# Performance work log

Hardware: AMD Instinct MI355X
Metric: run time of the kernel (lower is better)

Reference implementation:

```python
"""One inference step of a hybrid diffusion / flow-matching backbone (DEPTH = 4 layers).

Layer pattern: even layers = multi-head latent attention (MLA, group A) and chunked gMLP spatial gating
(group B) as parallel head groups behind one combined input projection and one output projection;
odd layers = multi-scale centred pooling mixer (C). Every layer is followed by a squared-ReLU MLP.
Every sub-layer: RMSNorm -> adaLN (shift, scale) -> mixer -> adaLN gate -> residual add. Final RMSNorm.
Context tokens are modulated by c_ctx and read only context; latent tokens are modulated by c and,
in MLA, attend in one softmax to all latent keys plus all cached context keys.

Inputs:
  x_prompt  (BATCH, SEQ, D_MODEL)            context tokens of new requests (group i)
  x_sample  (DEC_BATCH, DEC_SEQ, D_MODEL)    noisy latent tokens on a GRID_W-wide grid (group ii)
  cache_ckv (DEC_BATCH, N_AB, PAST_LEN, KV_LORA_RANK)  cached normalised compressed KV latent per MLA layer
  cache_kpe (DEC_BATCH, N_AB, PAST_LEN, QK_ROPE_DIM)   cached decoupled rotary key (no position) per MLA layer
  c (DEC_BATCH, D_MODEL), c_ctx (D_MODEL,), then weights.
Outputs tuple:
  y_prompt (BATCH, SEQ, D_MODEL), y_sample (DEC_BATCH, DEC_SEQ, D_MODEL),
  new_ckv (BATCH, N_AB, SEQ, KV_LORA_RANK), new_kpe (BATCH, N_AB, SEQ, QK_ROPE_DIM)
"""
import jax, jax.numpy as jnp
from jax import lax

D_MODEL = 1024
BATCH = 32
SEQ = 256
DEPTH = 4
DEC_BATCH = 4
DEC_SEQ = 4096
PAST_LEN = 512

GRID_W = 64
N_AB = (DEPTH + 1) // 2
N_C = DEPTH // 2
MLA_HEADS = 8
QK_NOPE_DIM = 64
QK_ROPE_DIM = 32
V_HEAD_DIM = 64
Q_LORA_RANK = 384
KV_LORA_RANK = 256
ROPE_BASE = 10000.0
ROPE_AXIS_DIM = QK_ROPE_DIM // 2
Q_BLOCK = 128
ATTN_SCALE = (QK_NOPE_DIM + QK_ROPE_DIM) ** -0.5
GMLP_GROUPS = 8
GMLP_CHUNK = 128
GMLP_WIDTH = D_MODEL // 2
GMLP_GROUP_DIM = GMLP_WIDTH // GMLP_GROUPS
QA_END = Q_LORA_RANK
KVA_END = QA_END + KV_LORA_RANK
KPE_END = KVA_END + QK_ROPE_DIM
IN_AB = KPE_END + 2 * GMLP_WIDTH
MIX_AB = MLA_HEADS * V_HEAD_DIM + GMLP_WIDTH
POOL_WINDOWS = (2, 4, 8, 16)
POOL_GROUP_DIM = D_MODEL // len(POOL_WINDOWS)
D_FF = 4 * D_MODEL
N_MOD = 6
EPS = 1e-6


def rms_norm(x, g):
    x32 = x.astype(jnp.float32)
    y = x32 * lax.rsqrt(jnp.mean(x32 * x32, axis=-1, keepdims=True) + EPS)
    return (y * g.astype(jnp.float32)).astype(x.dtype)


def axial_angles(n_tokens):
    rows = n_tokens // GRID_W
    row = jnp.repeat(jnp.arange(rows), GRID_W).astype(jnp.float32)
    col = jnp.tile(jnp.arange(GRID_W), rows).astype(jnp.float32)
    inv = ROPE_BASE ** (-jnp.arange(0, ROPE_AXIS_DIM, 2, dtype=jnp.float32) / ROPE_AXIS_DIM)
    return jnp.stack([row[:, None] * inv, col[:, None] * inv], axis=1)


def apply_axial_rope(x, ang):
    B, T, H, _ = x.shape
    F = QK_ROPE_DIM // 4
    xr = x.reshape(B, T, H, 2, 2, F)
    x1, x2 = xr[..., 0, :], xr[..., 1, :]
    cos = jnp.cos(ang)[:, None].astype(x.dtype)
    sin = jnp.sin(ang)[:, None].astype(x.dtype)
    out = jnp.stack([x1 * cos - x2 * sin, x2 * cos + x1 * sin], axis=-2)
    return out.reshape(x.shape)


def mla_attention(q_nope, q_pe, k_nope, k_pe, v):
    B, T, H, _ = q_nope.shape
    nb = T // Q_BLOCK
    qn = q_nope.reshape(B, nb, Q_BLOCK, H, QK_NOPE_DIM).swapaxes(0, 1)
    qp = q_pe.reshape(B, nb, Q_BLOCK, H, QK_ROPE_DIM).swapaxes(0, 1)

    def block(args):
        qn_b, qp_b = args
        s = (jnp.einsum('bqhd,bkhd->bhqk', qn_b, k_nope)
             + jnp.einsum('bqhd,bkd->bhqk', qp_b, k_pe))
        p = jax.nn.softmax(s.astype(jnp.float32) * ATTN_SCALE, axis=-1).astype(v.dtype)
        return jnp.einsum('bhqk,bkhd->bqhd', p, v)

    o = lax.map(block, (qn, qp))
    return o.swapaxes(0, 1).reshape(B, T, H * V_HEAD_DIM)


def chunk_gmlp(u, v, v_g, w_s, b_s):
    B, T, _ = v.shape
    vn = rms_norm(v, v_g).reshape(B, T // GMLP_CHUNK, GMLP_CHUNK, GMLP_GROUPS, GMLP_GROUP_DIM)
    s = jnp.einsum('gpq,bnqgc->bnpgc', w_s, vn) + b_s.T[:, :, None]
    return u * s.reshape(B, T, GMLP_WIDTH)


def mixer_ab(h, w_in, q_a_g, kv_a_g, w_q_b, w_kv_b, v_g, w_s, b_s, w_out, ang, ctx_ckv, ctx_kpe):
    B, T, _ = h.shape
    z = h @ w_in
    q_a, kv_a, k_pe = z[..., :QA_END], z[..., QA_END:KVA_END], z[..., KVA_END:KPE_END]
    uv = jax.nn.gelu(z[..., KPE_END:])
    q = (rms_norm(q_a, q_a_g) @ w_q_b).reshape(B, T, MLA_HEADS, QK_NOPE_DIM + QK_ROPE_DIM)
    q_nope, q_pe = q[..., :QK_NOPE_DIM], q[..., QK_NOPE_DIM:]
    c_kv = rms_norm(kv_a, kv_a_g)
    if ang is None:
        keys_ckv, keys_kpe = c_kv, k_pe
    else:
        q_pe = apply_axial_rope(q_pe, ang)
        k_pe_rot = apply_axial_rope(k_pe[:, :, None, :], ang)[:, :, 0, :]
        keys_ckv = jnp.concatenate([ctx_ckv, c_kv], axis=1)
        keys_kpe = jnp.concatenate([ctx_kpe, k_pe_rot], axis=1)
    L = keys_ckv.shape[1]
    kv = (keys_ckv @ w_kv_b).reshape(B, L, MLA_HEADS, QK_NOPE_DIM + V_HEAD_DIM)
    k_nope, v = kv[..., :QK_NOPE_DIM], kv[..., QK_NOPE_DIM:]
    attn = mla_attention(q_nope, q_pe, k_nope, keys_kpe, v)
    gm = chunk_gmlp(uv[..., :GMLP_WIDTH], uv[..., GMLP_WIDTH:], v_g, w_s, b_s)
    out = jnp.concatenate([attn, gm], axis=-1) @ w_out
    return out, c_kv, k_pe


def pool_mixer(h, w_pool, scale):
    B, T, _ = h.shape
    h32 = h.astype(jnp.float32)
    cs = jnp.concatenate([jnp.zeros_like(h32[:, :1]), jnp.cumsum(h32, axis=1)], axis=1)
    t = jnp.arange(T)
    outs = []
    for gi, w in enumerate(POOL_WINDOWS):
        sl = slice(gi * POOL_GROUP_DIM, (gi + 1) * POOL_GROUP_DIM)
        start = jnp.clip(t - w // 2, 0, T)
        end = jnp.clip(t + w // 2, 0, T)
        cnt = (end - start).astype(jnp.float32)[None, :, None]
        mean = (cs[:, end, sl] - cs[:, start, sl]) / cnt
        outs.append((mean - h32[..., sl]).astype(h.dtype) @ w_pool[gi])
    return jnp.concatenate(outs, axis=-1) * scale


def squared_relu_mlp(h, w1, w2):
    a = jax.nn.relu(h @ w1)
    return (a * a) @ w2


def trunk(x, cond, ang, ctx_ckv, ctx_kpe, w_mod, b_mod, norm1_g, norm2_g, w_in_ab, q_a_g, kv_a_g,
          w_q_b, w_kv_b, gmlp_v_g, w_spatial, b_spatial, w_out_ab, w_pool, pool_scale,
          w_ff1, w_ff2, final_g):
    ckv_list, kpe_list = [], []
    for l in range(DEPTH):
        mod = (jax.nn.silu(cond) @ w_mod[l] + b_mod[l]).reshape(-1, 1, N_MOD * D_MODEL)
        sh1, sc1, g1, sh2, sc2, g2 = jnp.split(mod, N_MOD, axis=-1)
        h = rms_norm(x, norm1_g[l]) * (1 + sc1) + sh1
        if l % 2 == 0:
            i = l // 2
            c_ckv = None if ang is None else ctx_ckv[:, i]
            c_kpe = None if ang is None else ctx_kpe[:, i]
            mix, ckv, kpe = mixer_ab(h, w_in_ab[i], q_a_g[i], kv_a_g[i], w_q_b[i], w_kv_b[i],
                                     gmlp_v_g[i], w_spatial[i], b_spatial[i], w_out_ab[i],
                                     ang, c_ckv, c_kpe)
            if ang is None:
                ckv_list.append(ckv)
                kpe_list.append(kpe)
        else:
            mix = pool_mixer(h, w_pool[l // 2], pool_scale[l // 2])
        x = x + g1 * mix
        h = rms_norm(x, norm2_g[l]) * (1 + sc2) + sh2
        x = x + g2 * squared_relu_mlp(h, w_ff1[l], w_ff2[l])
    return rms_norm(x, final_g), ckv_list, kpe_list


def setup_inputs(seed: int = 0) -> dict:
    key = jax.random.key(seed)
    ks = jax.random.split(key, 26)
    f32 = jnp.float32

    def nrm(k, shape, scale):
        return jax.random.normal(k, shape, f32) * scale

    def gain(k, shape):
        return 1.0 + 0.02 * jax.random.normal(k, shape, f32)

    D = D_MODEL
    return {
        'x_prompt': nrm(ks[0], (BATCH, SEQ, D), 1.0),
        'x_sample': nrm(ks[1], (DEC_BATCH, DEC_SEQ, D), 1.0),
        'cache_ckv': nrm(ks[2], (DEC_BATCH, N_AB, PAST_LEN, KV_LORA_RANK), 1.0),
        'cache_kpe': nrm(ks[3], (DEC_BATCH, N_AB, PAST_LEN, QK_ROPE_DIM), 1.0),
        'c': nrm(ks[4], (DEC_BATCH, D), 1.0),
        'c_ctx': nrm(ks[5], (D,), 1.0),
        'w_mod': nrm(ks[6], (DEPTH, D, N_MOD * D), 0.5 * D ** -0.5),
        'b_mod': nrm(ks[7], (DEPTH, N_MOD * D), 0.02),
        'norm1_g': gain(ks[8], (DEPTH, D)),
        'norm2_g': gain(ks[9], (DEPTH, D)),
        'w_in_ab': nrm(ks[10], (N_AB, D, IN_AB), D ** -0.5),
        'q_a_g': gain(ks[11], (N_AB, Q_LORA_RANK)),
        'kv_a_g': gain(ks[12], (N_AB, KV_LORA_RANK)),
        'w_q_b': nrm(ks[13], (N_AB, Q_LORA_RANK, MLA_HEADS * (QK_NOPE_DIM + QK_ROPE_DIM)), Q_LORA_RANK ** -0.5),
        'w_kv_b': nrm(ks[14], (N_AB, KV_LORA_RANK, MLA_HEADS * (QK_NOPE_DIM + V_HEAD_DIM)), KV_LORA_RANK ** -0.5),
        'gmlp_v_g': gain(ks[15], (N_AB, GMLP_WIDTH)),
        'w_spatial': nrm(ks[16], (N_AB, GMLP_GROUPS, GMLP_CHUNK, GMLP_CHUNK), GMLP_CHUNK ** -0.5),
        'b_spatial': gain(ks[17], (N_AB, GMLP_GROUPS, GMLP_CHUNK)),
        'w_out_ab': nrm(ks[18], (N_AB, MIX_AB, D), MIX_AB ** -0.5),
        'w_pool': nrm(ks[19], (N_C, len(POOL_WINDOWS), POOL_GROUP_DIM, POOL_GROUP_DIM), POOL_GROUP_DIM ** -0.5),
        'pool_scale': gain(ks[20], (N_C, D)),
        'w_ff1': nrm(ks[21], (DEPTH, D, D_FF), D ** -0.5),
        'w_ff2': nrm(ks[22], (DEPTH, D_FF, D), D_FF ** -0.5),
        'final_g': gain(ks[23], (D,)),
    }


def reference(x_prompt, x_sample, cache_ckv, cache_kpe, c, c_ctx, w_mod, b_mod, norm1_g, norm2_g,
              w_in_ab, q_a_g, kv_a_g, w_q_b, w_kv_b, gmlp_v_g, w_spatial, b_spatial, w_out_ab,
              w_pool, pool_scale, w_ff1, w_ff2, final_g):
    y_prompt, ckv_list, kpe_list = trunk(
        x_prompt, c_ctx, None, None, None, w_mod, b_mod, norm1_g, norm2_g, w_in_ab, q_a_g, kv_a_g,
        w_q_b, w_kv_b, gmlp_v_g, w_spatial, b_spatial, w_out_ab, w_pool, pool_scale,
        w_ff1, w_ff2, final_g)
    new_ckv = jnp.stack(ckv_list, axis=1)
    new_kpe = jnp.stack(kpe_list, axis=1)
    ang = axial_angles(x_sample.shape[1])
    y_sample, _, _ = trunk(
        x_sample, c, ang, cache_ckv, cache_kpe, w_mod, b_mod, norm1_g, norm2_g, w_in_ab, q_a_g, kv_a_g,
        w_q_b, w_kv_b, gmlp_v_g, w_spatial, b_spatial, w_out_ab, w_pool, pool_scale,
        w_ff1, w_ff2, final_g)
    return (y_prompt, y_sample, new_ckv, new_kpe)
```

## Files before the change

### kernel.hip

```cpp
#include <hip/hip_runtime.h>
#include <hip/hip_cooperative_groups.h>
#include <cstdio>
#include <cstdint>
namespace cg = cooperative_groups;

#ifndef MK_COOP
#define MK_COOP 1
#endif

#define DI __device__ __forceinline__
#define LAS __attribute__((address_space(3)))
typedef unsigned short bf16_t;
typedef short bf16x8 __attribute__((ext_vector_type(8)));
typedef float f32x2 __attribute__((ext_vector_type(2)));
typedef float f32x4 __attribute__((ext_vector_type(4)));
typedef float f32x16 __attribute__((ext_vector_type(16)));
typedef unsigned u32x2 __attribute__((ext_vector_type(2)));
typedef unsigned u32x4 __attribute__((ext_vector_type(4)));
typedef __bf16 bf16x2_t __attribute__((ext_vector_type(2)));

constexpr int D = 1024, T_CTX = 8192, T_LAT = 16384, T = T_CTX + T_LAT;
constexpr int LLAT = 4608, KR = T_CTX + 4 * LLAT;
constexpr int NZ = 1792, FF = 4096;
constexpr int MODW = 6144;
// ... 315 lines not shown
                    const u32x4 c0 = src[0], c1 = src[1], c2 = src[2], c3 = src[3];
                    dst[0] = c0; dst[1] = c1; dst[2] = c2; dst[3] = c3;
                }
            }
        } else if (mode == EM_VT) {
            const int kr0 = u.pn * 256;
            size_t base; int L, l0;
            if (kr0 < T_CTX) { const int b = kr0 >> 8; L = 256; l0 = 0; base = (size_t)b * 8 * 64 * 256; }
            else { const int kk = kr0 - T_CTX, b = kk / LLAT; L = LLAT; l0 = kk - b * LLAT; base = VT_CTX + (size_t)b * 8 * 64 * LLAT; }
#pragma unroll
            for (int ai = 0; ai < 2; ++ai)
#pragma unroll
                for (int m = 0; m < 4; ++m) {
                    const int f = row0 + ai * 128 + m * 16;
#pragma unroll
                    for (int bj = 0; bj < 2; ++bj) {
                        const int l = l0 + wc * 32 + 8 * fq + bj * 128;
                        const f32x4 v0 = acc[ai][bj][m][0], v1 = acc[ai][bj][m][1];
                        u32x4 w; w.x = pk_bf16(v0[0], v0[1]); w.y = pk_bf16(v0[2], v0[3]); w.z = pk_bf16(v1[0], v1[1]); w.w = pk_bf16(v1[2], v1[3]);
                        *(u32x4*)(O + base + (size_t)f * L + l) = w;
                    }
                }
        } else {
            typedef _Float16 h16x8_t __attribute__((ext_vector_type(8)));
            typedef float f32x8_t __attribute__((ext_vector_type(8)));
            _Float16* X = (_Float16*)O;
            const int b = cond_of_row(u.pm * 256);
            const float* gp = gate + (size_t)b * MODW;
#pragma unroll
            for (int bj = 0; bj < 2; ++bj) {
                const int c = col0 + bj * 128;
                f32x4 g0 = *(const f32x4*)(gp + c), g1 = *(const f32x4*)(gp + c + 4);
                if (cscale) { g0 = g0 * *(const f32x4*)(cscale + c); g1 = g1 * *(const f32x4*)(cscale + c + 4); }
                h16x8_t xv[2][4];
#pragma unroll
                for (int ai = 0; ai < 2; ++ai)
#pragma unroll
                    for (int m = 0; m < 4; ++m) {
                        if (ai == 1 && u.mh) continue;
                        const int row = row0 + (u.mh == 2 ? 128 : 0) + ai * 128 + m * 16;
                        xv[ai][m] = *(const h16x8_t*)(X + (size_t)row * D + c);
                    }
#pragma unroll
                for (int ai = 0; ai < 2; ++ai)
#pragma unroll
                    for (int m = 0; m < 4; ++m) {
                        if (ai == 1 && u.mh) continue;
                        const int row = row0 + (u.mh == 2 ? 128 : 0) + ai * 128 + m * 16;
                        const f32x4 a0 = acc[ai][bj][m][0] * g0, a1 = acc[ai][bj][m][1] * g1;
                        f32x8_t xf = __builtin_convertvector(xv[ai][m], f32x8_t);
                        xf[0] += a0[0]; xf[1] += a0[1]; xf[2] += a0[2]; xf[3] += a0[3]; xf[4] += a1[0]; xf[5] += a1[1]; xf[6] += a1[2]; xf[7] += a1[3];
                        *(h16x8_t*)(X + (size_t)row * D + c) = __builtin_convertvector(xf, h16x8_t);
                    }
            }
        }
    }
};

struct TDesc { const float* src; bf16_t* dst; int ld, K, N, perm, tiled; };
DI int tperm(int perm, int n) {
    if (perm == 0) return n;
    if (perm == 1) return n < 672 ? n : (n < 768 ? -1 : n - 96);
    if (perm == 2) { const int h = n / 96, j = n - h * 96; if (j < 64) return n; const int jj = j - 64, a = jj >> 4, r = jj & 15, f = r >> 1, pp = r & 1; return h * 96 + 64 + a * 16 + pp * 8 + f; }
    if (perm == 3) return (n >> 6) * 128 + (n & 63);
    return (n >> 6) * 128 + 64 + (n & 63);
}
DI bool tdesc_find(KP p, int tile, TDesc& d, int& local) {
    int t = tile;
#define TD_TRY(SRC, DST, LD, KK, NN, PERM) { const int cnt = ((KK) / 64) * ((NN) / 32); if (t < cnt) { d.src = (SRC); d.dst = (DST); d.ld = (LD); d.K = (KK); d.N = (NN); d.perm = (PERM) & 15; d.tiled = (PERM) >> 4; local = t; return true; } t -= cnt; }
    for (int i = 0; i < 4; ++i) TD_TRY(p->in[I_WFF1] + (size_t)i * 1024 * FF, (bf16_t*)(p->ws + WS_WFF1) + (size_t)i * FF * 1024, FF, 1024, FF, 0)
    for (int i = 0; i < 4; ++i) TD_TRY(p->in[I_WFF2] + (size_t)i * FF * 1024, (bf16_t*)(p->ws + WS_WFF2) + (size_t)i * 1024 * FF, 1024, FF, 1024, 16)
    for (int i = 0; i < 2; ++i) TD_TRY(p->in[I_WIN] + (size_t)i * 1024 * 1696, (bf16_t*)(p->ws + WS_WIN) + (size_t)i * NZ * 1024, 1696, 1024, NZ, 1)
    for (int i = 0; i < 2; ++i) TD_TRY(p->in[I_WOUT] + (size_t)i * 1024 * 1024, (bf16_t*)(p->ws + WS_WOUT) + (size_t)i * 1024 * 1024, 1024, 1024, 1024, 0)
    for (int i = 0; i < 2; ++i) TD_TRY(p->in[I_WQB] + (size_t)i * 384 * 768, (bf16_t*)(p->ws + WS_WQB) + (size_t)i * 768 * 384, 768, 384, 768, 2)
    for (int i = 0; i < 2; ++i) TD_TRY(p->in[I_WKVB] + (size_t)i * 256 * 1024, (bf16_t*)(p->ws + WS_WK) + (size_t)i * 512 * 256, 1024, 256, 512, 3)
    for (int i = 0; i < 2; ++i) TD_TRY(p->in[I_WKVB] + (size_t)i * 256 * 1024, (bf16_t*)(p->ws + WS_WV) + (size_t)i * 512 * 256, 1024, 256, 512, 4)
    for (int i = 0; i < 8; ++i) TD_TRY(p->in[I_WPOOL] + (size_t)i * 256 * 256, (bf16_t*)(p->ws + WS_WPOOL) + (size_t)i * 256 * 256, 256, 256, 256, 0)
#undef TD_TRY
    return false;
}
constexpr int N_TITEMS = 2 * 896 + 2 * 144 + 2 * 64 + 2 * 64 + 2 * 512 + 8 * 32 + 4 * 2048 + 4 * 2048;
constexpr int N_MODU = 4 * 48;

DI void prologue_phase(int tid_o, int bid_o, KP p, LAS unsigned char* lds) {
    const int tid = tid_o, wid = tid >> 6, lane = tid & 63;
    LAS float* lf = (LAS float*)lds;
    for (int u = bid_o; u < N_MODU; u += gridDim.x) {
        const int l = u / 48, cb = u % 48;
        LAS float* sl = lf;
        LAS float* red = lf + 5120;
        for (int idx = tid; idx < 5120; idx += 512) { const int r = idx >> 10, k = idx & 1023; const float c = r < 4 ? p->in[I_C][r * 1024 + k] : p->in[I_CCTX][k]; sl[idx] = c / (1.f + __expf(-c)); }
        __syncthreads();
        float a[5][2];
#pragma unroll
        for (int r = 0; r < 5; ++r) { a[r][0] = 0.f; a[r][1] = 0.f; }
        const float* wp = p->in[I_WMOD] + ((size_t)l * 1024 + wid * 128) * MODW + cb * 128 + lane * 2;
#pragma unroll 16
        for (int kk = 0; kk < 128; ++kk) {
            const f32x2 wv = __builtin_nontemporal_load((const f32x2*)(wp + (size_t)kk * MODW));
#pragma unroll
            for (int r = 0; r < 5; ++r) { const float s = sl[r * 1024 + wid * 128 + kk]; a[r][0] += s * wv.x; a[r][1] += s * wv.y; }
        }
#pragma unroll
        for (int r = 0; r < 5; ++r) { red[(wid * 5 + r) * 128 + lane * 2] = a[r][0]; red[(wid * 5 + r) * 128 + lane * 2 + 1] = a[r][1]; }
        __syncthreads();
        for (int idx = tid; idx < 640; idx += 512) {
            const int r = idx >> 7, c = idx & 127; float s = p->in[I_BMOD][l * MODW + cb * 128 + c];
#pragma unroll
            for (int w = 0; w < 8; ++w) s += red[(w * 5 + r) * 128 + c];
            ((float*)(p->ws + WS_MOD))[(size_t)(l * 5 + r) * MODW + cb * 128 + c] = s;
        }
        __syncthreads();
    }
    for (int idx = bid_o * 512 + tid; idx < 32768; idx += gridDim.x * 512) {
        const int e0 = idx * 8;
        const f32x4 a = *(const f32x4*)(p->in[I_WSP] + e0), b = *(const f32x4*)(p->in[I_WSP] + e0 + 4);
        u32x4 w; w.x = pk_bf16(a[0], a[1]); w.y = pk_bf16(a[2], a[3]); w.z = pk_bf16(b[0], b[1]); w.w = pk_bf16(b[2], b[3]);
        *(u32x4*)((bf16_t*)(p->ws + WS_WSP) + e0) = w;
    }
    LAS float* sc = (LAS float*)(lds + 40960 + wid * 8448);
    const int G = gridDim.x;
    const bool lowb = bid_o < N_MODU && G > N_MODU;
    const int pool0 = G > N_MODU ? (N_TITEMS / 32) * 21 : N_TITEMS;
    const int it_begin = lowb ? bid_o * 8 + wid : (G > N_MODU ? pool0 + (bid_o - N_MODU) * 8 + wid : bid_o * 8 + wid);
    const int it_end = lowb ? pool0 : N_TITEMS;
    const int it_step = lowb ? N_MODU * 8 : (G > N_MODU ? (G - N_MODU) * 8 : G * 8);
    for (int it = it_begin; it < it_end; it += it_step) {
        TDesc d; int local;
        if (!tdesc_find(p, it, d, local)) continue;
        const int tiles_n = d.N / 32, tn = local % tiles_n, tk = local / tiles_n, n0 = tn * 32, k0 = tk * 64;
        { const int c = lane & 31, kh = lane >> 5; const int scol = tperm(d.perm, n0 + c);
            const float* sp = d.src + (size_t)(k0 + kh * 32) * d.ld + (scol >= 0 ? scol : 0);
            float v[32];
#pragma unroll
            for (int j = 0; j < 32; ++j) v[j] = scol >= 0 ? __builtin_nontemporal_load(sp + (size_t)j * d.ld) : 0.f;
#pragma unroll
            for (int j = 0; j < 32; ++j) sc[(kh * 32 + j) * 33 + c] = v[j]; }
        { const int ch = lane & 7, n = lane >> 3;
#pragma unroll
            for (int j4 = 0; j4 < 4; ++j4) { const int nn = n + 8 * j4; const LAS float* q = sc + (8 * ch) * 33 + nn;
                u32x4 o; o.x = pk_bf16(q[0 * 33], q[1 * 33]); o.y = pk_bf16(q[2 * 33], q[3 * 33]); o.z = pk_bf16(q[4 * 33], q[5 * 33]); o.w = pk_bf16(q[6 * 33], q[7 * 33]);
                bf16_t* dp = d.tiled ? d.dst + ((size_t)((n0 + nn) >> 8) * (d.K / 64) + tk) * 16384 + (size_t)((n0 + nn) & 255) * 64 + 8 * ch : d.dst + (size_t)(n0 + nn) * d.K + k0 + 8 * ch;
                *(u32x4*)dp = o; } }
    }
}

typedef _Float16 h16x4 __attribute__((ext_vector_type(4)));
DI void norm_phase(int tid_o, int bid_o, KP p, int layer, int which, bool first, bool final_) {
    const int wid = tid_o >> 6, lane = tid_o & 63;
    const float* gw = final_ ? p->in[I_FG] : (which == 0 ? p->in[I_N1G] : p->in[I_N2G]) + layer * D;
    bf16_t* H = (bf16_t*)(p->ws + WS_DELTA);
    _Float16* X16 = (_Float16*)(p->ws + WS_H);
    constexpr int NR = 4;
    for (int row0 = (bid_o * 8 + wid) * NR; row0 < T; row0 += gridDim.x * 8 * NR) {
        f32x4 v[NR][4];
        if (first) {
#pragma unroll
            for (int r = 0; r < NR; ++r) {
                const int row = row0 + r;
                const float* xr = row < T_CTX ? p->in[I_XP] + (size_t)row * D : p->in[I_XS] + (size_t)(row - T_CTX) * D;
#pragma unroll
                for (int j = 0; j < 4; ++j) v[r][j] = *(const f32x4*)(xr + j * 256 + lane * 4);
            }
        } else {
#pragma unroll
            for (int r = 0; r < NR; ++r)
#pragma unroll
                for (int j = 0; j < 4; ++j) v[r][j] = __builtin_convertvector(*(const h16x4*)(X16 + (size_t)(row0 + r) * D + j * 256 + lane * 4), f32x4);
        }
        float ss[NR];
#pragma unroll
        for (int r = 0; r < NR; ++r) {
            ss[r] = 0.f;
#pragma unroll
            for (int j = 0; j < 4; ++j) ss[r] += v[r][j][0] * v[r][j][0] + v[r][j][1] * v[r][j][1] + v[r][j][2] * v[r][j][2] + v[r][j][3] * v[r][j][3];
        }
#pragma unroll
        for (int o = 32; o; o >>= 1)
#pragma unroll
            for (int r = 0; r < NR; ++r) ss[r] += __shfl_xor(ss[r], o);
        float rs[NR];
#pragma unroll
        for (int r = 0; r < NR; ++r) rs[r] = rsqrtf(ss[r] * (1.f / D) + EPS);
        if (final_) {
#pragma unroll
            for (int j = 0; j < 4; ++j) {
                const int c = j * 256 + lane * 4; const f32x4 g4 = *(const f32x4*)(gw + c);
#pragma unroll
                for (int r = 0; r < NR; ++r) *(f32x4*)(p->out + (size_t)(row0 + r) * D + c) = v[r][j] * rs[r] * g4;
            }
        } else {
            if (first) {
#pragma unroll
                for (int r = 0; r < NR; ++r)
#pragma unroll
                    for (int j = 0; j < 4; ++j) *(h16x4*)(X16 + (size_t)(row0 + r) * D + j * 256 + lane * 4) = __builtin_convertvector(v[r][j], h16x4);
            }
            const float* md = (const float*)(p->ws + WS_MOD) + (size_t)(layer * 5 + cond_of_row(row0)) * MODW + (which ? 3 * D : 0);
#pragma unroll
            for (int j = 0; j < 4; ++j) {
                const int c = j * 256 + lane * 4;
                const f32x4 g4 = *(const f32x4*)(gw + c), sh = *(const f32x4*)(md + c), sc = *(const f32x4*)(md + D + c);
                const f32x4 gm = g4 * (sc + 1.f);
#pragma unroll
                for (int r = 0; r < NR; ++r) {
                    const f32x4 y = v[r][j] * rs[r] * gm + sh;
                    u32x2 w; w.x = pk_bf16(y[0], y[1]); w.y = pk_bf16(y[2], y[3]);
                    *(u32x2*)(H + (size_t)(row0 + r) * D + c) = w;
                }
            }
        }
    }
}

DI void rowop_phase(int tid_o, int bid_o, KP p, int i) {
    const int wid = tid_o >> 6, lane = tid_o & 63;
    const bf16_t* Z = (const bf16_t*)(p->ws + WS_Z);
    bf16_t* QN = (bf16_t*)(p->ws + WS_QN); bf16_t* CKV = (bf16_t*)(p->ws + WS_CKV); bf16_t* KPE = (bf16_t*)(p->ws + WS_KPE); bf16_t* VN = (bf16_t*)(p->ws + WS_VN);
    const float* qag = p->in[I_QAG] + i * 384; const float* kvg = p->in[I_KVAG] + i * 256; const float* vg = p->in[I_VG] + i * 512;
    constexpr int NR = 4;
    for (int it0 = (bid_o * 8 + wid) * NR; it0 < T; it0 += gridDim.x * 8 * NR) {
        u32x2 zz[NR][5];
#pragma unroll
        for (int r = 0; r < NR; ++r) {
            const bf16_t* zr = Z + (size_t)(it0 + r) * NZ;
            zz[r][0] = *(const u32x2*)(zr + 4 * lane); zz[r][1] = *(const u32x2*)(zr + 4 * (64 + lane)); zz[r][2] = *(const u32x2*)(zr + 4 * (128 + (lane < 40 ? lane : 0)));
            zz[r][3] = *(const u32x2*)(zr + 4 * (320 + lane)); zz[r][4] = *(const u32x2*)(zr + 4 * (384 + lane));
        }
#pragma unroll
        for (int r = 0; r < NR; ++r) {
            const int row = it0 + r;
            const u32x2 z0 = zz[r][0], z1 = zz[r][1], z2 = zz[r][2], z5 = zz[r][3], z6 = zz[r][4];
            float a0[4] = {bf_lo(z0.x), bf_hi(z0.x), bf_lo(z0.y), bf_hi(z0.y)};
            float a1[4] = {bf_lo(z1.x), bf_hi(z1.x), bf_lo(z1.y), bf_hi(z1.y)};
            float a2[4] = {bf_lo(z2.x), bf_hi(z2.x), bf_lo(z2.y), bf_hi(z2.y)};
            float a5[4] = {bf_lo(z5.x), bf_hi(z5.x), bf_lo(z5.y), bf_hi(z5.y)};
            float a6[4] = {bf_lo(z6.x), bf_hi(z6.x), bf_lo(z6.y), bf_hi(z6.y)};
            const float s0 = a0[0] * a0[0] + a0[1] * a0[1] + a0[2] * a0[2] + a0[3] * a0[3];
            const float s1 = a1[0] * a1[0] + a1[1] * a1[1] + a1[2] * a1[2] + a1[3] * a1[3];
            const float s2 = a2[0] * a2[0] + a2[1] * a2[1] + a2[2] * a2[2] + a2[3] * a2[3];
            const float s5 = a5[0] * a5[0] + a5[1] * a5[1] + a5[2] * a5[2] + a5[3] * a5[3] + a6[0] * a6[0] + a6[1] * a6[1] + a6[2] * a6[2] + a6[3] * a6[3];
            const float ssq = wave_sum(s0 + (lane < 32 ? s1 : 0.f));
            const float sskv = wave_sum((lane >= 32 ? s1 : 0.f) + (lane < 32 ? s2 : 0.f));
            const float ssv = wave_sum(s5);
            const float rq = rsqrtf(ssq * (1.f / 384.f) + EPS), rkv = rsqrtf(sskv * (1.f / 256.f) + EPS), rv = rsqrtf(ssv * (1.f / 512.f) + EPS);
            int krow, l, L; size_t kfbase; bool lat = row >= T_CTX; int b, tt;
            if (!lat) { b = row >> 8; tt = row & 255; krow = row; l = tt; L = 256; kfbase = (size_t)b * 8 * 256 * 96; }
            else { const int r2 = row - T_CTX; b = r2 >> 12; tt = r2 & 4095; krow = T_CTX + b * LLAT + 512 + tt; l = 512 + tt; L = LLAT; kfbase = KF_CTX + (size_t)b * 8 * LLAT * 96; }
            { const int c = 4 * lane; const f32x4 g = *(const f32x4*)(qag + c); u32x2 w; w.x = pk_bf16(a0[0] * rq * g[0], a0[1] * rq * g[1]); w.y = pk_bf16(a0[2] * rq * g[2], a0[3] * rq * g[3]); *(u32x2*)(QN + (size_t)row * 384 + c) = w; }
            if (lane < 32) { const int c = 256 + 4 * lane; const f32x4 g = *(const f32x4*)(qag + c); u32x2 w; w.x = pk_bf16(a1[0] * rq * g[0], a1[1] * rq * g[1]); w.y = pk_bf16(a1[2] * rq * g[2], a1[3] * rq * g[3]); *(u32x2*)(QN + (size_t)row * 384 + c) = w; }
            {
                const bool hi = lane >= 32; const int c = hi ? 4 * (lane - 32) : 128 + 4 * lane;
                const f32x4 g = *(const f32x4*)(kvg + c);
                f32x4 y;
#pragma unroll
                for (int e = 0; e < 4; ++e) y[e] = (hi ? a1[e] : a2[e]) * rkv * g[e];
                u32x2 w; w.x = pk_bf16(y[0], y[1]); w.y = pk_bf16(y[2], y[3]);
                *(u32x2*)(CKV + (size_t)krow * 256 + c) = w;
                if (!lat) *(f32x4*)(p->out + OUT_CKV + ((size_t)(b * 2 + i) * 256 + tt) * 256 + c) = y;
            }
            {
                const int j0 = ((lane - 32) & 7) * 4;
                float o[4], pr[4], op[4];
#pragma unroll
                for (int e = 0; e < 4; ++e) pr[e] = __shfl_xor(a2[e], 2);
                const int ax = j0 >> 4, pbit = (j0 >> 3) & 1, f0 = j0 & 7;
                if (lat) {
                    const float pos = (float)(ax == 0 ? (tt >> 6) : (tt & 63));
#pragma unroll
                    for (int e = 0; e < 4; ++e) { float s, cs; sincos_rr(pos * rope_inv(f0 + e), s, cs); o[e] = pbit ? (a2[e] * cs + pr[e] * s) : (a2[e] * cs - pr[e] * s); }
                } else {
#pragma unroll
                    for (int e = 0; e < 4; ++e) o[e] = a2[e];
                }
#pragma unroll
                for (int e = 0; e < 4; ++e) op[e] = __shfl_xor(o[e], 2);
                if (lane >= 32 && lane < 40) {
                    if (!lat) *(f32x4*)(p->out + OUT_KPE + ((size_t)(b * 2 + i) * 256 + tt) * 32 + j0) = (f32x4){a2[0], a2[1], a2[2], a2[3]};
                    u32x2 w;
                    if (pbit == 0) { w.x = pk_bf16(o[0], op[0]); w.y = pk_bf16(o[1], op[1]); }
                    else { w.x = pk_bf16(op[2], o[2]); w.y = pk_bf16(op[3], o[3]); }
                    *(u32x2*)(KPE + (size_t)krow * 32 + ax * 16 + 2 * (f0 + 2 * pbit)) = w;
                }
            }
            { const int c = 4 * lane; const f32x4 g = *(const f32x4*)(vg + c); u32x2 w; w.x = pk_bf16(a5[0] * rv * g[0], a5[1] * rv * g[1]); w.y = pk_bf16(a5[2] * rv * g[2], a5[3] * rv * g[3]); *(u32x2*)(VN + (size_t)row * 512 + c) = w; }
            { const int c = 256 + 4 * lane; const f32x4 g = *(const f32x4*)(vg + c); u32x2 w; w.x = pk_bf16(a6[0] * rv * g[0], a6[1] * rv * g[1]); w.y = pk_bf16(a6[2] * rv * g[2], a6[3] * rv * g[3]); *(u32x2*)(VN + (size_t)row * 512 + c) = w; }
        }
    }
    for (int it = bid_o * 8 + wid; it < 2048; it += gridDim.x * 8) {
        {
            const int r = it, b = r >> 9, pp = r & 511;
            const float* src = p->in[I_CCKV] + ((size_t)(b * 2 + i) * 512 + pp) * 256;
            const f32x4 v = *(const f32x4*)(src + 4 * lane);
            u32x2 w; w.x = pk_bf16(v[0], v[1]); w.y = pk_bf16(v[2], v[3]);
            *(u32x2*)(CKV + (size_t)(T_CTX + b * LLAT + pp) * 256 + 4 * lane) = w;
            {
                const f32x4 k = *(const f32x4*)(p->in[I_CKPE] + ((size_t)(b * 2 + i) * 512 + pp) * 32 + 4 * (lane & 7));
                const int j0 = 4 * (lane & 7), ax = j0 >> 4, pbit = (j0 >> 3) & 1, f0 = j0 & 7;
                float op[4];
#pragma unroll
                for (int e = 0; e < 4; ++e) op[e] = __shfl_xor(k[e], 2);
                if (lane < 8) {
                    u32x2 w;
                    if (pbit == 0) { w.x = pk_bf16(k[0], op[0]); w.y = pk_bf16(k[1], op[1]); }
                    else { w.x = pk_bf16(op[2], k[2]); w.y = pk_bf16(op[3], k[3]); }
                    *(u32x2*)(KPE + (size_t)(T_CTX + b * LLAT + pp) * 32 + ax * 16 + 2 * (f0 + 2 * pbit)) = w;
                }
            }
        }
    }
}

constexpr int AK_ROW = 208, AV_ROW = 136, AK_BUF = 64 * AK_ROW, AV_BUF = 64 * AV_ROW, AV_OFF = 2 * AK_BUF;
#define MFMA32(a, b, c) __builtin_amdgcn_mfma_f32_32x32x16_bf16((a), (b), (c), 0, 0, 0)
DI void attn_unit(int tid_o, LAS unsigned char* lds, const bf16_t* Qb, const bf16_t* Kb, const bf16_t* Vb, int L, bf16_t* Ob) {
    const int tid = tid_o, wid = tid >> 6, lane = tid & 63, r32 = lane & 31, hh = lane >> 5;
    bf16x8 qf[6];
    { const bf16_t* qp = Qb + (size_t)(wid * 32 + r32) * 768 + hh * 8;
#pragma unroll
        for (int s = 0; s < 6; ++s) qf[s] = *(const bf16x8*)(qp + s * 16); }
    const bool lo256 = tid < 256;
    const int c1 = tid + 512;
    const bf16_t* g0 = Kb; const unsigned go0 = (tid / 12) * 96 + (tid % 12) * 8;
    const unsigned l0 = (tid / 12) * AK_ROW + (tid % 12) * 16;
    const bf16_t* g1 = lo256 ? Kb : Vb; const unsigned go1 = lo256 ? (c1 / 12) * 96 + (c1 % 12) * 8 : (unsigned)((tid - 256) >> 3) * L + ((tid - 256) & 7) * 8;
    const unsigned l1 = lo256 ? (c1 / 12) * AK_ROW + (c1 % 12) * 16 : AV_OFF + ((tid - 256) >> 3) * AV_ROW + ((tid - 256) & 7) * 16;
    const bf16_t* g2 = Vb; const unsigned go2 = (unsigned)((tid + 256) >> 3) * L + ((tid + 256) & 7) * 8;
    const unsigned l2 = AV_OFF + ((tid + 256) >> 3) * AV_ROW + ((tid + 256) & 7) * 16;
    const int st1 = lo256 ? 64 * 96 : 64;
    const int nt = L / 64;
    u32x4 s0r, s1r, s2r;
    s0r = *(const u32x4*)(g0 + go0); s1r = *(const u32x4*)(g1 + go1); if (lo256) s2r = *(const u32x4*)(g2 + go2);
    {
        *(LAS u32x4*)(lds + l0) = s0r;
        if (lo256) { *(LAS u32x4*)(lds + l1) = s1r; *(LAS u32x2*)(lds + l2) = (u32x2){s2r.x, s2r.y}; *(LAS u32x2*)(lds + l2 + 8) = (u32x2){s2r.z, s2r.w}; }
        else { *(LAS u32x2*)(lds + l1) = (u32x2){s1r.x, s1r.y}; *(LAS u32x2*)(lds + l1 + 8) = (u32x2){s1r.z, s1r.w}; }
    }
    __syncthreads();
    f32x16 o0, o1;
#pragma unroll
    for (int e = 0; e < 16; ++e) { o0[e] = 0.f; o1[e] = 0.f; }
    float mrun = -INFINITY, lsum = 0.f;
    if (wid >= 4) __builtin_amdgcn_s_setprio(1);
    for (int kt = 0; kt < nt; ++kt) {
        const int buf = kt & 1;
        const bool pre = kt + 1 < nt;
        if (pre) {
            s0r = *(const u32x4*)(g0 + (go0 + (unsigned)(kt + 1) * 64 * 96)); s1r = *(const u32x4*)(g1 + (go1 + (unsigned)(kt + 1) * st1)); if (lo256) s2r = *(const u32x4*)(g2 + (go2 + (unsigned)(kt + 1) * 64));
        }
        f32x16 sa, sb;
#pragma unroll
        for (int e = 0; e < 16; ++e) { sa[e] = 0.f; sb[e] = 0.f; }
        const LAS unsigned char* kb = lds + buf * AK_BUF + r32 * AK_ROW + hh * 16;
        __builtin_amdgcn_s_setprio(1);
#pragma unroll
        for (int s = 0; s < 6; ++s) {
            const bf16x8 a0 = *(const LAS bf16x8*)(kb + s * 32), a1 = *(const LAS bf16x8*)(kb + 32 * AK_ROW + s * 32);
            sa = MFMA32(a0, qf[s], sa); sb = MFMA32(a1, qf[s], sb);
        }
        __builtin_amdgcn_s_setprio(0);
        __builtin_amdgcn_sched_barrier(0);
        float mx = fmaxf(sa[0], sb[0]);
#pragma unroll
        for (int e = 1; e < 16; ++e) mx = fmaxf(fmaxf(mx, sa[e]), sb[e]);
        mx = fmaxf(mx, __shfl_xor(mx, 32));
        if (__builtin_amdgcn_ballot_w64(mx - mrun > 8.f) != 0ull) {
            const float mn = fmaxf(mrun, mx);
            const float alpha = __builtin_amdgcn_exp2f(mrun - mn);
            lsum *= alpha; o0 = o0 * alpha; o1 = o1 * alpha;
            mrun = mn;
        }
        float ps = 0.f;
#pragma unroll
        for (int e = 0; e < 16; ++e) { sa[e] = __builtin_amdgcn_exp2f(sa[e] - mrun); ps += sa[e]; }
#pragma unroll
        for (int e = 0; e < 16; ++e) { sb[e] = __builtin_amdgcn_exp2f(sb[e] - mrun); ps += sb[e]; }
        lsum += ps;
        __builtin_amdgcn_sched_barrier(0);
        const LAS unsigned char* vb = lds + AV_OFF + buf * AV_BUF + r32 * AV_ROW + hh * 8;
#pragma unroll
        for (int kb2 = 0; kb2 < 2; ++kb2)
#pragma unroll
            for (int s = 0; s < 2; ++s) {
                u32x4 pw;
                if (kb2 == 0) { pw.x = pk_bf16(sa[8 * s + 0], sa[8 * s + 1]); pw.y = pk_bf16(sa[8 * s + 2], sa[8 * s + 3]); pw.z = pk_bf16(sa[8 * s + 4], sa[8 * s + 5]); pw.w = pk_bf16(sa[8 * s + 6], sa[8 * s + 7]); }
                else { pw.x = pk_bf16(sb[8 * s + 0], sb[8 * s + 1]); pw.y = pk_bf16(sb[8 * s + 2], sb[8 * s + 3]); pw.z = pk_bf16(sb[8 * s + 4], sb[8 * s + 5]); pw.w = pk_bf16(sb[8 * s + 6], sb[8 * s + 7]); }
                const bf16x8 pb = __builtin_bit_cast(bf16x8, pw);
                const int ko = (kb2 * 32 + 16 * s) * 2;
                const u32x2 v0l = *(const LAS u32x2*)(vb + ko), v0h = *(const LAS u32x2*)(vb + ko + 16);
                const u32x2 v1l = *(const LAS u32x2*)(vb + 32 * AV_ROW + ko), v1h = *(const LAS u32x2*)(vb + 32 * AV_ROW + ko + 16);
                const bf16x8 va0 = __builtin_bit_cast(bf16x8, (u32x4){v0l.x, v0l.y, v0h.x, v0h.y});
                const bf16x8 va1 = __builtin_bit_cast(bf16x8, (u32x4){v1l.x, v1l.y, v1h.x, v1h.y});
                o0 = MFMA32(va0, pb, o0); o1 = MFMA32(va1, pb, o1);
            }
        if (pre) {
            const unsigned bo = (buf ^ 1) * AK_BUF, vo = (buf ^ 1) * AV_BUF;
            *(LAS u32x4*)(lds + bo + l0) = s0r;
            if (lo256) { *(LAS u32x4*)(lds + bo + l1) = s1r; *(LAS u32x2*)(lds + vo + l2) = (u32x2){s2r.x, s2r.y}; *(LAS u32x2*)(lds + vo + l2 + 8) = (u32x2){s2r.z, s2r.w}; }
            else { *(LAS u32x2*)(lds + vo + l1) = (u32x2){s1r.x, s1r.y}; *(LAS u32x2*)(lds + vo + l1 + 8) = (u32x2){s1r.z, s1r.w}; }
        }
        __syncthreads();
    }
    __builtin_amdgcn_s_setprio(0);
    const float lt = lsum + __shfl_xor(lsum, 32);
    const float inv = 1.f / lt;
    bf16_t* op = Ob + (size_t)(wid * 32 + r32) * D + 4 * hh;
#pragma unroll
    for (int g = 0; g < 4; ++g) {
        u32x2 w0; w0.x = pk_bf16(o0[4 * g] * inv, o0[4 * g + 1] * inv); w0.y = pk_bf16(o0[4 * g + 2] * inv, o0[4 * g + 3] * inv);
        u32x2 w1; w1.x = pk_bf16(o1[4 * g] * inv, o1[4 * g + 1] * inv); w1.y = pk_bf16(o1[4 * g + 2] * inv, o1[4 * g + 3] * inv);
        *(u32x2*)(op + 8 * g) = w0; *(u32x2*)(op + 32 + 8 * g) = w1;
    }
}
DI void attn_phase(int tid_o, int bid_o, KP p, LAS unsigned char* lds) {
    const bf16_t* Q = (const bf16_t*)(p->ws + WS_Q); const bf16_t* KF = (const bf16_t*)(p->ws + WS_KF); const bf16_t* VT = (const bf16_t*)(p->ws + WS_VT);
    bf16_t* MIX = (bf16_t*)((unsigned char*)p->out);
    for (int u = bid_o; u < 768; u += gridDim.x) {
        if (u < 512) {
            const int x = u & 7, r = u >> 3, bh = x * 4 + (r >> 4), qb = r & 15, b = bh >> 3, h = bh & 7;
            const int tok0 = T_CTX + b * 4096 + qb * 256;
            attn_unit(tid_o, lds, Q + (size_t)tok0 * 768 + h * 96, KF + KF_CTX + (size_t)(b * 8 + h) * LLAT * 96, VT + VT_CTX + (size_t)(b * 8 + h) * 64 * LLAT, LLAT, MIX + (size_t)tok0 * D + h * 64);
        } else {
            const int bh = u - 512, b = bh >> 3, h = bh & 7;
            const int tok0 = b * 256;
            attn_unit(tid_o, lds, Q + (size_t)tok0 * 768 + h * 96, KF + (size_t)(b * 8 + h) * 256 * 96, VT + (size_t)(b * 8 + h) * 64 * 256, 256, MIX + (size_t)tok0 * D + h * 64);
        }
    }
}

DI void spatial_phase(int tid_o, int bid_o, KP p, LAS unsigned char* lds, int i) {
    const int tid = tid_o, wid = tid >> 6, lane = tid & 63, fr = lane & 15, fq = lane >> 4;
    const bf16_t* VN = (const bf16_t*)(p->ws + WS_VN); const bf16_t* Z = (const bf16_t*)(p->ws + WS_Z); const bf16_t* WSP = (const bf16_t*)(p->ws + WS_WSP) + (size_t)i * 8 * 128 * 128;
    bf16_t* MIX = (bf16_t*)((unsigned char*)p->out);
    const float* bs = p->in[I_BSP] + i * 8 * 128;
    const int NU = (T / 128) * 8;
    u32x4 vv[2];
    if (bid_o < NU) {
        const int chunk = bid_o >> 3, g = bid_o & 7, tok0 = chunk * 128;
#pragma unroll
        for (int k = 0; k < 2; ++k) { const int id = tid + 512 * k, q = id >> 3, c0 = (id & 7) * 8; vv[k] = *(const u32x4*)(VN + (size_t)(tok0 + q) * 512 + g * 64 + c0); }
    }
    for (int u = bid_o; u < NU; u += gridDim.x) {
        const int chunk = u >> 3, g = u & 7, tok0 = chunk * 128;
#pragma unroll
        for (int k = 0; k < 2; ++k) {
            const int id = tid + 512 * k, q = id >> 3, c0 = (id & 7) * 8;
            const u32x4 v = vv[k];
            LAS bf16_t* dst = (LAS bf16_t*)(lds + c0 * 272 + q * 2);
            dst[0 * 136] = (bf16_t)(v.x & 0xffff); dst[1 * 136] = (bf16_t)(v.x >> 16); dst[2 * 136] = (bf16_t)(v.y & 0xffff); dst[3 * 136] = (bf16_t)(v.y >> 16);
            dst[4 * 136] = (bf16_t)(v.z & 0xffff); dst[5 * 136] = (bf16_t)(v.z >> 16); dst[6 * 136] = (bf16_t)(v.w & 0xffff); dst[7 * 136] = (bf16_t)(v.w >> 16);
        }
        __syncthreads();
        { const int un = u + gridDim.x;
          if (un < NU) { const int chn = un >> 3, gn = un & 7, tk0 = chn * 128;
#pragma unroll
            for (int k = 0; k < 2; ++k) { const int id = tid + 512 * k, q = id >> 3, c0 = (id & 7) * 8; vv[k] = *(const u32x4*)(VN + (size_t)(tk0 + q) * 512 + gn * 64 + c0); } } }
        const int prow = 16 * wid + fr, tok = tok0 + prow;
        u32x2 uu[4];
#pragma unroll
        for (int n = 0; n < 4; ++n) uu[n] = *(const u32x2*)(Z + (size_t)tok * NZ + 768 + g * 64 + 16 * n + 4 * fq);
        const float bias = bs[g * 128 + prow];
        bf16x8 wa[4];
#pragma unroll
        for (int k = 0; k < 4; ++k) wa[k] = *(const bf16x8*)(WSP + ((size_t)g * 128 + 16 * wid + fr) * 128 + 32 * k + fq * 8);
        f32x4 acc[4];
#pragma unroll
        for (int n = 0; n < 4; ++n) acc[n] = (f32x4){0.f, 0.f, 0.f, 0.f};
#pragma unroll
        for (int k = 0; k < 4; ++k) {
#pragma unroll
            for (int n = 0; n < 4; ++n) {
                const bf16x8 b = *(const LAS bf16x8*)(lds + (16 * n + fr) * 272 + (32 * k + fq * 8) * 2);
                acc[n] = __builtin_amdgcn_mfma_f32_16x16x32_bf16(b, wa[k], acc[n], 0, 0, 0);
            }
        }
#pragma unroll
        for (int n = 0; n < 4; ++n) {
            const int ch = g * 64 + 16 * n + 4 * fq;
            u32x2 w; w.x = pk_bf16(bf_lo(uu[n].x) * (acc[n][0] + bias), bf_hi(uu[n].x) * (acc[n][1] + bias)); w.y = pk_bf16(bf_lo(uu[n].y) * (acc[n][2] + bias), bf_hi(uu[n].y) * (acc[n][3] + bias));
            *(u32x2*)(MIX + (size_t)tok * D + 512 + ch) = w;
        }
        __syncthreads();
    }
}

template <int HW>
DI void pd_item(const bf16_t* hb, bf16_t* pb, int tt0, int len) {
    constexpr int NRW = 8 + 2 * HW;
    u32x4 rw[NRW];
#pragma unroll
    for (int k = 0; k < NRW; ++k) {
        const int t2 = tt0 - HW + k;
        rw[k] = (t2 >= 0 && t2 < len) ? *(const u32x4*)(hb + (size_t)t2 * D) : (u32x4){0u, 0u, 0u, 0u};
    }
    float sum[8];
#pragma unroll
    for (int e = 0; e < 8; ++e) sum[e] = 0.f;
#pragma unroll
    for (int k = 0; k < 2 * HW; ++k) {
        sum[0] += bf_lo(rw[k].x); sum[1] += bf_hi(rw[k].x); sum[2] += bf_lo(rw[k].y); sum[3] += bf_hi(rw[k].y); sum[4] += bf_lo(rw[k].z); sum[5] += bf_hi(rw[k].z); sum[6] += bf_lo(rw[k].w); sum[7] += bf_hi(rw[k].w);
    }
#pragma unroll
    for (int j = 0; j < 8; ++j) {
        const int tt = tt0 + j, lo = max(tt - HW, 0), hi = min(tt + HW, len);
        const float ic = 1.f / (float)(hi - lo);
        const u32x4 v = rw[j + HW];
        u32x4 w;
        w.x = pk_bf16(sum[0] * ic - bf_lo(v.x), sum[1] * ic - bf_hi(v.x)); w.y = pk_bf16(sum[2] * ic - bf_lo(v.y), sum[3] * ic - bf_hi(v.y));
        w.z = pk_bf16(sum[4] * ic - bf_lo(v.z), sum[5] * ic - bf_hi(v.z)); w.w = pk_bf16(sum[6] * ic - bf_lo(v.w), sum[7] * ic - bf_hi(v.w));
        *(u32x4*)(pb + (size_t)tt * D) = w;
        if (j < 7) {
            const u32x4 a = rw[j + 2 * HW], s2 = rw[j];
            sum[0] += bf_lo(a.x) - bf_lo(s2.x); sum[1] += bf_hi(a.x) - bf_hi(s2.x); sum[2] += bf_lo(a.y) - bf_lo(s2.y); sum[3] += bf_hi(a.y) - bf_hi(s2.y);
            sum[4] += bf_lo(a.z) - bf_lo(s2.z); sum[5] += bf_hi(a.z) - bf_hi(s2.z); sum[6] += bf_lo(a.w) - bf_lo(s2.w); sum[7] += bf_hi(a.w) - bf_hi(s2.w);
        }
    }
}
DI void pooldiff_phase(int tid_o, int bid_o, KP p) {
    const bf16_t* H = (const bf16_t*)(p->ws + WS_DELTA); bf16_t* PD = (bf16_t*)(p->ws + WS_PD);
    const int wid = tid_o >> 6, lane = tid_o & 63;
    for (int wi = bid_o * 8 + wid; wi < (T / 16) * 4; wi += gridDim.x * 8) {
        const int gi = wi & 3, tb = (wi >> 2) * 2 + (lane >> 5), c0 = gi * 256 + (lane & 31) * 8;
        const int tok0 = tb * 8;
        int s0, len;
        if (tok0 < T_CTX) { s0 = tok0 & ~255; len = 256; } else { s0 = T_CTX + ((tok0 - T_CTX) & ~4095); len = 4096; }
        const int tt0 = tok0 - s0;
        const bf16_t* hb = H + (size_t)s0 * D + c0; bf16_t* pb = PD + (size_t)s0 * D + c0;
        if (gi == 0) pd_item<1>(hb, pb, tt0, len);
        else if (gi == 1) pd_item<2>(hb, pb, tt0, len);
        else if (gi == 2) pd_item<4>(hb, pb, tt0, len);
        else pd_item<8>(hb, pb, tt0, len);
    }
}

DI void run_phase(int tid_o, int bid_o, KP p, LAS unsigned char* lds, int ph) {
    const float* MOD = (const float*)(p->ws + WS_MOD);

#ifndef DIS_PRO
    if (ph == 0) { prologue_phase(tid_o, bid_o, p, lds); return; }
#endif


#ifndef DIS_NORMF
    if (ph == 31) { norm_phase(tid_o, bid_o, p, 0, 0, false, true); return; }
#endif

    const int q = ph - 1, pair = q / 15, r = q % 15;
    const bool ab = r < 9;
    const int layer = pair * 2 + (ab ? 0 : 1), s = ab ? r : r - 9, i = pair;
    const int slot_n2 = ab ? 6 : 3;

#ifndef DIS_NORM
    if (s == 0) { norm_phase(tid_o, bid_o, p, layer, 0, layer == 0, false); return; }
    if (s == slot_n2) { norm_phase(tid_o, bid_o, p, layer, 1, false, false); return; }
#endif

// ... 222 lines not shown
```

Before: 3.114 ms.

## Prefetch next norm rows, drop lazy softmax rescale and wave priority tweak

In the norm phase, the fp16 residual rows for the next loop iteration are loaded into registers before the current rows are processed, so memory latency overlaps with compute. In the attention inner loop, the conditional (ballot-guarded, threshold 8) lazy rescaling of the running max is replaced by an unconditional online-softmax rescale every tile, and the max reduction is split into two loops. The extra s_setprio(1) for waves 4-7 is removed. This trades extra exp/multiply work per tile for simpler control flow, and the norm prefetch adds register pressure.

```diff
diff --git a/kernel.hip b/kernel.hip
--- a/kernel.hip
+++ b/kernel.hip
@@ -491,7 +491,18 @@
     bf16_t* H = (bf16_t*)(p->ws + WS_DELTA);
     _Float16* X16 = (_Float16*)(p->ws + WS_H);
     constexpr int NR = 4;
-    for (int row0 = (bid_o * 8 + wid) * NR; row0 < T; row0 += gridDim.x * 8 * NR) {
+    const int rstep = gridDim.x * 8 * NR;
+    h16x4 nx[NR][4];
+    if (!first) {
+        const int r0 = (bid_o * 8 + wid) * NR;
+        if (r0 < T) {
+#pragma unroll
+            for (int r = 0; r < NR; ++r)
+#pragma unroll
+                for (int j = 0; j < 4; ++j) nx[r][j] = *(const h16x4*)(X16 + (size_t)(r0 + r) * D + j * 256 + lane * 4);
+        }
+    }
+    for (int row0 = (bid_o * 8 + wid) * NR; row0 < T; row0 += rstep) {
         f32x4 v[NR][4];
         if (first) {
 #pragma unroll
@@ -505,7 +516,13 @@
 #pragma unroll
             for (int r = 0; r < NR; ++r)
 #pragma unroll
-                for (int j = 0; j < 4; ++j) v[r][j] = __builtin_convertvector(*(const h16x4*)(X16 + (size_t)(row0 + r) * D + j * 256 + lane * 4), f32x4);
+                for (int j = 0; j < 4; ++j) v[r][j] = __builtin_convertvector(nx[r][j], f32x4);
+            if (row0 + rstep < T) {
+#pragma unroll
+                for (int r = 0; r < NR; ++r)
+#pragma unroll
+                    for (int j = 0; j < 4; ++j) nx[r][j] = *(const h16x4*)(X16 + (size_t)(row0 + rstep + r) * D + j * 256 + lane * 4);
+            }
         }
         float ss[NR];
 #pragma unroll
@@ -680,7 +697,6 @@
 #pragma unroll
     for (int e = 0; e < 16; ++e) { o0[e] = 0.f; o1[e] = 0.f; }
     float mrun = -INFINITY, lsum = 0.f;
-    if (wid >= 4) __builtin_amdgcn_s_setprio(1);
     for (int kt = 0; kt < nt; ++kt) {
         const int buf = kt & 1;
         const bool pre = kt + 1 < nt;
@@ -699,22 +715,22 @@
         }
         __builtin_amdgcn_s_setprio(0);
         __builtin_amdgcn_sched_barrier(0);
-        float mx = fmaxf(sa[0], sb[0]);
-#pragma unroll
-        for (int e = 1; e < 16; ++e) mx = fmaxf(fmaxf(mx, sa[e]), sb[e]);
+        float mx = sa[0];
+#pragma unroll
+        for (int e = 1; e < 16; ++e) mx = fmaxf(mx, sa[e]);
+#pragma unroll
+        for (int e = 0; e < 16; ++e) mx = fmaxf(mx, sb[e]);
         mx = fmaxf(mx, __shfl_xor(mx, 32));
-        if (__builtin_amdgcn_ballot_w64(mx - mrun > 8.f) != 0ull) {
-            const float mn = fmaxf(mrun, mx);
-            const float alpha = __builtin_amdgcn_exp2f(mrun - mn);
-            lsum *= alpha; o0 = o0 * alpha; o1 = o1 * alpha;
-            mrun = mn;
-        }
+        const float mn = fmaxf(mrun, mx);
+        const float alpha = __builtin_amdgcn_exp2f(mrun - mn);
+        mrun = mn;
         float ps = 0.f;
 #pragma unroll
-        for (int e = 0; e < 16; ++e) { sa[e] = __builtin_amdgcn_exp2f(sa[e] - mrun); ps += sa[e]; }
-#pragma unroll
-        for (int e = 0; e < 16; ++e) { sb[e] = __builtin_amdgcn_exp2f(sb[e] - mrun); ps += sb[e]; }
-        lsum += ps;
+        for (int e = 0; e < 16; ++e) { sa[e] = __builtin_amdgcn_exp2f(sa[e] - mn); ps += sa[e]; }
+#pragma unroll
+        for (int e = 0; e < 16; ++e) { sb[e] = __builtin_amdgcn_exp2f(sb[e] - mn); ps += sb[e]; }
+        lsum = lsum * alpha + ps;
+        o0 = o0 * alpha; o1 = o1 * alpha;
         __builtin_amdgcn_sched_barrier(0);
         const LAS unsigned char* vb = lds + AV_OFF + buf * AV_BUF + r32 * AV_ROW + hh * 8;
 #pragma unroll
@@ -740,7 +756,6 @@
         }
         __syncthreads();
     }
-    __builtin_amdgcn_s_setprio(0);
     const float lt = lsum + __shfl_xor(lsum, 32);
     const float inv = 1.f / lt;
     bf16_t* op = Ob + (size_t)(wid * 32 + r32) * D + 4 * hh;
```

Result: no change. 3.107 ms (-0.2%).
